# Kernel tuning notes

Measured on AMD Instinct MI355X. Metric: run time of the kernel, lower is better.

## Reference

```python
import math
import jax, jax.numpy as jnp
from jax import lax
import numpy as np

D_MODEL = 1024
BATCH = 1
SEQ = 16384
DEPTH = 4

GRID_W = 64
CTX_LEN = 256
CHUNK = 64
N_BRANCH = 3
BRANCH_W = D_MODEL // 2
NORM_EPS = 1e-6
RW_HEAD = 64
RW_HEADS = BRANCH_W // RW_HEAD
RW_DECAY_LORA = 64
RW_A_LORA = 64
RW_G_LORA = 128
RW_GN_EPS = 64e-5
GLA_HEADS = 4
GLA_DK = 64
GLA_DV = BRANCH_W // GLA_HEADS
GLA_GATE_LORA = 16
GLA_GATE_NORM = 16.0
GDN_HEADS = 4
GDN_HEAD = BRANCH_W // GDN_HEADS
GDN_CONV = 5
MLP_HIDDEN = 4 * D_MODEL
RW_COLS = 3 * BRANCH_W + 2 * RW_DECAY_LORA + 2 * RW_A_LORA + RW_G_LORA
GLA_COLS = 2 * GLA_HEADS * GLA_DK + 2 * BRANCH_W + 2 * GLA_GATE_LORA
GDN_COLS = 4 * BRANCH_W + 4 * GDN_HEADS
GATE_COLS = N_BRANCH * D_MODEL
IN_COLS = RW_COLS + GLA_COLS + GDN_COLS + GATE_COLS


def _split(t, sizes):
    return jnp.split(t, np.cumsum(sizes)[:-1].tolist(), axis=-1)


def rmsnorm(t, g):
    tf = t.astype(jnp.float32)
    tf = tf * lax.rsqrt(jnp.mean(tf * tf, axis=-1, keepdims=True) + NORM_EPS)
    return (tf * g.astype(jnp.float32)).astype(t.dtype)


def l2norm(t):
    tf = t.astype(jnp.float32)
    return tf * lax.rsqrt(jnp.sum(tf * tf, axis=-1, keepdims=True) + 1e-12)


def seg_flip(t, n_ctx):
    return jnp.concatenate([jnp.flip(t[:, :n_ctx], 1), jnp.flip(t[:, n_ctx:], 1)], axis=1)


def dir_stack(t_fwd, t_bwd, n_ctx):
    return jnp.stack([t_fwd, seg_flip(t_bwd, n_ctx)], axis=0)


def dir_pair(t, n_ctx):
    return dir_stack(t[:, :, 0], t[:, :, 1], n_ctx)


def dir_merge(o, n_ctx):
    return o[0] + seg_flip(o[1], n_ctx)


def _centred_dwconv(t, w):
    k = w.shape[0]
    pad = k // 2
    n = t.shape[1]
    tp = jnp.pad(t, ((0, 0), (pad, pad), (0, 0)))
    out = tp[:, 0:n] * w[0]
    for i in range(1, k):
        out = out + tp[:, i:i + n] * w[i]
    return out


def seg_dwconv(t, w, n_ctx):
    return jnp.concatenate([_centred_dwconv(t[:, :n_ctx], w), _centred_dwconv(t[:, n_ctx:], w)], axis=1)


def to_colmajor(t, n_ctx, rows):
    lat = t[:, n_ctx:]
    b, n = lat.shape[:2]
    tail = lat.shape[2:]
    lat = lat.reshape((b, rows, GRID_W) + tail).swapaxes(1, 2).reshape((b, n) + tail)
    return jnp.concatenate([t[:, :n_ctx], lat], axis=1)


def from_colmajor(t, n_ctx, rows):
    lat = t[:, n_ctx:]
    b, n = lat.shape[:2]
    tail = lat.shape[2:]
    lat = lat.reshape((b, GRID_W, rows) + tail).swapaxes(1, 2).reshape((b, n) + tail)
    return jnp.concatenate([t[:, :n_ctx], lat], axis=1)


def seg_modulate(t, n_ctx, shift_c, scale_c, shift_l, scale_l):
    tc = t[:, :n_ctx] * (1 + scale_c) + shift_c
    tl = t[:, n_ctx:] * (1 + scale_l[:, None]) + shift_l[:, None]
    return jnp.concatenate([tc, tl], axis=1)


def seg_gate(t, n_ctx, gate_c, gate_l):
    return jnp.concatenate([t[:, :n_ctx] * gate_c, t[:, n_ctx:] * gate_l[:, None]], axis=1)


def rwkv7_scan(r, w, k, v, kk, b):
    def step(s, inp):
        r_t, w_t, k_t, v_t, kk_t, b_t = inp
        sa = jnp.einsum('zbhvk,zbhk->zbhv', s, kk_t)
        s = s * w_t[..., None, :] - sa[..., :, None] * b_t[..., None, :] + v_t[..., :, None] * k_t[..., None, :]
        return s, jnp.einsum('zbhvk,zbhk->zbhv', s, r_t)
    nd, bsz, _, h, n = r.shape
    s0 = jnp.zeros((nd, bsz, h, n, n), jnp.float32)
    xs = tuple(jnp.moveaxis(t, 2, 0) for t in (r, w, k, v, kk, b))
    _, y = lax.scan(step, s0, xs)
    return jnp.moveaxis(y, 0, 2)


def gla_chunked(q, k, v, log_a):
    nd, bsz, L, h, dk = q.shape
    dv = v.shape[-1]
    n = L // CHUNK
    cs = lambda t: t.reshape(nd, bsz, n, CHUNK, h, t.shape[-1])
    q, k, v, log_a = cs(q), cs(k), cs(v), cs(log_a)
    bcum = jnp.cumsum(log_a, axis=3)
    b_end = bcum[:, :, :, -1:]
    q_dec = q * jnp.exp(bcum)
    k_inv = k * jnp.exp(-bcum)
    k_end = k * jnp.exp(b_end - bcum)
    causal = jnp.tril(jnp.ones((CHUNK, CHUNK), jnp.float32))
    att = jnp.einsum('zbnthk,zbnshk->zbnhts', q_dec, k_inv) * causal
    o_intra = jnp.einsum('zbnhts,zbnshv->zbnthv', att, v)
    decay_end = jnp.exp(b_end[:, :, :, 0])

    def step(s, inp):
        q_c, k_c, v_c, dec = inp
        o = jnp.einsum('zbthk,zbhkv->zbthv', q_c, s)
        s = s * dec[..., None] + jnp.einsum('zbshk,zbshv->zbhkv', k_c, v_c)
        return s, o
    s0 = jnp.zeros((nd, bsz, h, dk, dv), jnp.float32)
    xs = tuple(jnp.moveaxis(t, 2, 0) for t in (q_dec, k_end, v, decay_end))
    _, o_inter = lax.scan(step, s0, xs)
    return (o_intra + jnp.moveaxis(o_inter, 0, 2)).reshape(nd, bsz, L, h, dv)


def gated_delta_chunked(q, k, v, g, beta):
    nd, bsz, L, h, dk = q.shape
    dv = v.shape[-1]
    n = L // CHUNK
    heads_first = lambda t: jnp.moveaxis(t.reshape(nd, bsz, n, CHUNK, h, -1), 4, 3)
    q, k, v = heads_first(q), heads_first(k), heads_first(v)
    g = jnp.moveaxis(g.reshape(nd, bsz, n, CHUNK, h), 4, 3)
    beta = jnp.moveaxis(beta.reshape(nd, bsz, n, CHUNK, h), 4, 3)
    gam = jnp.cumsum(g, axis=-1)
    incl = jnp.tril(jnp.ones((CHUNK, CHUNK), bool))
    strict = jnp.tril(jnp.ones((CHUNK, CHUNK), bool), -1)
    diff = gam[..., :, None] - gam[..., None, :]
    decay = jnp.where(incl, jnp.exp(jnp.where(incl, diff, 0.0)), 0.0)
    kk = jnp.einsum('zbnhtk,zbnhsk->zbnhts', k, k)
    a_mat = jnp.eye(CHUNK, dtype=jnp.float32) + jnp.where(strict, beta[..., :, None] * kk * decay, 0.0)
    u = lax.linalg.triangular_solve(a_mat, beta[..., None] * v, left_side=True, lower=True, unit_diagonal=True)
    wk = lax.linalg.triangular_solve(a_mat, (beta * jnp.exp(gam))[..., None] * k, left_side=True, lower=True, unit_diagonal=True)
    qk = jnp.einsum('zbnhtk,zbnhsk->zbnhts', q, k) * decay
    q_dec = q * jnp.exp(gam)[..., None]
    k_end = k * jnp.exp(gam[..., -1:] - gam)[..., None]
    dec_end = jnp.exp(gam[..., -1])

    def step(s, inp):
        u_c, wk_c, qk_c, qd_c, ke_c, de_c = inp
        w_c = u_c - jnp.einsum('zbhsk,zbhkv->zbhsv', wk_c, s)
        o = jnp.einsum('zbhtk,zbhkv->zbhtv', qd_c, s) + jnp.einsum('zbhts,zbhsv->zbhtv', qk_c, w_c)
        s = s * de_c[..., None, None] + jnp.einsum('zbhsk,zbhsv->zbhkv', ke_c, w_c)
        return s, o
    s0 = jnp.zeros((nd, bsz, h, dk, dv), jnp.float32)
    xs = tuple(jnp.moveaxis(t, 2, 0) for t in (u, wk, qk, q_dec, k_end, dec_end))
    _, o = lax.scan(step, s0, xs)
    o = jnp.moveaxis(o, 0, 2)
    return jnp.moveaxis(o, 3, 4).reshape(nd, bsz, L, h, dv)


def rwkv7_branch(p, n_ctx, w0, w2, a0, a2, g2, k_k, k_a, r_k, ln_w, ln_b):
    bsz, L, _ = p.shape
    H, N = RW_HEADS, RW_HEAD
    f32 = jnp.float32
    r, k, v, wl, al, gl = _split(p, [BRANCH_W] * 3 + [2 * RW_DECAY_LORA, 2 * RW_A_LORA, RW_G_LORA])
    wl = wl.reshape(bsz, L, 2, RW_DECAY_LORA)
    al = al.reshape(bsz, L, 2, RW_A_LORA)
    w = -jax.nn.softplus(-(w0 + jnp.einsum('blze,zec->blzc', jnp.tanh(wl), w2))) - 0.5
    decay = jnp.exp(-jnp.exp(w.astype(f32)))
    a = jax.nn.sigmoid(a0 + jnp.einsum('blze,zec->blzc', al, a2)).astype(f32)
    g = jax.nn.sigmoid(gl) @ g2
    kk = l2norm((k * k_k).reshape(bsz, L, H, N))
    k_dir = (k[:, :, None] * (1 + (a - 1) * k_a)).reshape(bsz, L, 2, H, N)
    b_dir = kk[:, :, None] * a.reshape(bsz, L, 2, H, N)
    r_h = r.reshape(bsz, L, H, N).astype(f32)
    v_h = v.reshape(bsz, L, H, N).astype(f32)
    y = rwkv7_scan(dir_stack(r_h, r_h, n_ctx), dir_pair(decay.reshape(bsz, L, 2, H, N), n_ctx),
                   dir_pair(k_dir, n_ctx), dir_stack(v_h, v_h, n_ctx), dir_stack(kk, kk, n_ctx),
                   dir_pair(b_dir, n_ctx))
    y = dir_merge(y, n_ctx)
    mu = jnp.mean(y, axis=-1, keepdims=True)
    var = jnp.mean(jnp.square(y - mu), axis=-1, keepdims=True)
    y = (y - mu) * lax.rsqrt(var + RW_GN_EPS) * ln_w.reshape(H, N) + ln_b.reshape(H, N)
    bonus = jnp.einsum('blhn,blzhn,hn->blh', r_h, k_dir, r_k)[..., None] * v_h
    y = (y + bonus).reshape(bsz, L, BRANCH_W)
    return (y * g.astype(f32)).astype(p.dtype)


def gla_branch(p, n_ctx, rows, a2, ab, norm_g):
    bsz, L, _ = p.shape
    H, K, V = GLA_HEADS, GLA_DK, GLA_DV
    f32 = jnp.float32
    q, k, v, og, al = _split(p, [H * K, H * K, H * V, H * V, 2 * GLA_GATE_LORA])
    z = jnp.einsum('blze,zek->blzk', al.reshape(bsz, L, 2, GLA_GATE_LORA), a2) + ab
    log_a = (jax.nn.log_sigmoid(z.astype(f32)) / GLA_GATE_NORM).reshape(bsz, L, 2, H, K)
    q = q.reshape(bsz, L, H, K).astype(f32) * K ** -0.5
    k = k.reshape(bsz, L, H, K).astype(f32)
    v = v.reshape(bsz, L, H, V).astype(f32)
    q, k, v, log_a = (to_colmajor(t, n_ctx, rows) for t in (q, k, v, log_a))
    o = gla_chunked(dir_stack(q, q, n_ctx), dir_stack(k, k, n_ctx), dir_stack(v, v, n_ctx), dir_pair(log_a, n_ctx))
    o = from_colmajor(dir_merge(o, n_ctx), n_ctx, rows)
    o = rmsnorm(o, norm_g) * jax.nn.silu(og.reshape(bsz, L, H, V).astype(f32))
    return o.reshape(bsz, L, BRANCH_W).astype(p.dtype)


def gdn_branch(p, n_ctx, conv_w, a_log, dt_bias, norm_g):
    bsz, L, _ = p.shape
    H, K = GDN_HEADS, GDN_HEAD
    f32 = jnp.float32
    qkv, zg, a, b = _split(p, [3 * BRANCH_W, BRANCH_W, 2 * H, 2 * H])
    qkv = jax.nn.silu(seg_dwconv(qkv, conv_w, n_ctx))
    q, k, v = _split(qkv, [BRANCH_W] * 3)
    q = l2norm(q.reshape(bsz, L, H, K)) * K ** -0.5
    k = l2norm(k.reshape(bsz, L, H, K))
    v = v.reshape(bsz, L, H, K).astype(f32)
    g = -jnp.exp(a_log.astype(f32)) * jax.nn.softplus((a.reshape(bsz, L, 2, H) + dt_bias).astype(f32))
    beta = jax.nn.sigmoid(b.reshape(bsz, L, 2, H).astype(f32))
    o = gated_delta_chunked(dir_stack(q, q, n_ctx), dir_stack(k, k, n_ctx), dir_stack(v, v, n_ctx),
# ... rest of the reference not shown
```

## Files before the change

kernel.hip:

```cpp
#include <hip/hip_runtime.h>
#include <hip/hip_cooperative_groups.h>
#include <cstdio>
#include <cstdint>
namespace cg = cooperative_groups;

#define LAS __attribute__((address_space(3)))
typedef unsigned short bf16_t;
typedef short bf16x8 __attribute__((ext_vector_type(8)));
typedef float f32x4 __attribute__((ext_vector_type(4)));
typedef float f32x2 __attribute__((ext_vector_type(2)));
typedef unsigned u32x4 __attribute__((ext_vector_type(4)));
typedef unsigned u32x2 __attribute__((ext_vector_type(2)));

constexpr int L = 16640, NCTX = 256, NLAT = 16384, DM = 1024, BW = 512, DEPTH = 4;
constexpr int IN_COLS = 8624;
constexpr int NMAIN = 5888;
constexpr int NWIN = 8960;
constexpr int R_LD = 2048, PG_LD = 3840;
constexpr int GLA_Q = 0, GLA_K = 256, GLA_V = 512, GLA_OG = 1024, GLA_AL = 1536;
constexpr int GDN_QKV = 1568, GDN_ZG = 3104, GDN_A = 3616, GDN_B = 3624;
constexpr int YRW_COL = 1568;

constexpr size_t al256(size_t x) { return (x + 255) & ~(size_t)255; }
constexpr size_t OFF_MOD = 0;
// ... 407 lines not shown
#pragma unroll
            for (int i = 0; i < TT + 4; ++i) { const int rr = t0 - 2 + i; xv[i] = (rr >= 0 && rr < L) ? bf2f(PG[(size_t)rr * PG_LD + GDN_QKV + 1024 + c]) : 0.f; }
#pragma unroll
            for (int tt = 0; tt < TT; ++tt) { const int t = t0 + tt; float sv = 0.f;
#pragma unroll
                for (int i = 0; i < 5; ++i) { const int rr = t + i - 2; const bool ok_ = (rr >= 0) && (rr < L) && ((rr < NCTX) == (t < NCTX)); if (ok_) sv += xv[tt + i] * cwv[i]; }
                GDNC[(size_t)t * 1536 + 1024 + c] = f2bf(silu_(sv)); }
        }
        float oq[TT], ok[TT];
        {
            float cwq[5], cwk[5], xq[TT + 4], xk[TT + 4];
#pragma unroll
            for (int i = 0; i < 5; ++i) { cwq[i] = cw[i * 1536 + c]; cwk[i] = cw[i * 1536 + 512 + c]; }
#pragma unroll
            for (int i = 0; i < TT + 4; ++i) { const int rr = t0 - 2 + i;
                if (rr >= 0 && rr < L) { const bf16_t* rp = PG + (size_t)rr * PG_LD + GDN_QKV + c; xq[i] = bf2f(rp[0]); xk[i] = bf2f(rp[512]); } else { xq[i] = 0.f; xk[i] = 0.f; } }
#pragma unroll
            for (int tt = 0; tt < TT; ++tt) {
                const int t = t0 + tt; float sq = 0.f, sk = 0.f;
#pragma unroll
                for (int i = 0; i < 5; ++i) { const int rr = t + i - 2; const bool ok_ = (rr >= 0) && (rr < L) && ((rr < NCTX) == (t < NCTX));
                    if (ok_) { sq += xq[tt + i] * cwq[i]; sk += xk[tt + i] * cwk[i]; } }
                oq[tt] = silu_(sq); ok[tt] = silu_(sk);
                const float pq = wave_sum(oq[tt] * oq[tt]), pk = wave_sum(ok[tt] * ok[tt]);
                if ((tid & 63) == 0) { red[(tt * 8 + wave) * 2 + 0] = pq; red[(tt * 8 + wave) * 2 + 1] = pk; }
            }
        }
        __syncthreads();
#pragma unroll
        for (int tt = 0; tt < TT; ++tt) {
            const int w0i = (wave >> 1) * 2;
            const float ssq = red[(tt * 8 + w0i) * 2 + 0] + red[(tt * 8 + w0i + 1) * 2 + 0], ssk = red[(tt * 8 + w0i) * 2 + 1] + red[(tt * 8 + w0i + 1) * 2 + 1];
            bf16_t* gp = GDNC + (size_t)(t0 + tt) * 1536 + c;
            gp[0] = f2bf(oq[tt] * rsqrtf(ssq + 1e-12f) * 0.08838834764831845f); gp[512] = f2bf(ok[tt] * rsqrtf(ssk + 1e-12f));
        }
        if (tid < TT * 16) { const int tt = tid >> 4, j = tid & 15, t = t0 + tt;
            float o;
            if (j < 8) { const float a = bf2f(PG[(size_t)t * PG_LD + GDN_A + j]); o = __expf(-__expf(alog[j]) * softplus_(a + dtb[j])); }
            else o = sigmoid_(bf2f(PG[(size_t)t * PG_LD + GDN_B + (j - 8)]));
            GDNGB[t * 16 + j] = o; }
        __syncthreads();
    }
}
__device__ __forceinline__ void build_wl(const P& p, int l, int wg, int nwg) {
    const float* w2 = p.in[I_RWW2] + (size_t)l * 2 * 64 * 512; const float* a2 = p.in[I_RWA2] + (size_t)l * 2 * 64 * 512; const float* g2 = p.in[I_RWG2] + (size_t)l * 128 * 512;
    bf16_t* WL = (bf16_t*)(p.ws + OFF_WL);
    const int tid = otid();
    for (int it = wg * 512 + tid; it < 2560 * 64; it += nwg * 512) {
        const int kc = it / 2560, n = it - kc * 2560, k0 = kc * 8, blk = n >> 9, cc = n & 511;
        const float* src = nullptr; int kb = 0, kn = 0;
        if (blk == 0) { src = w2; kb = 0; kn = 64; } else if (blk == 1) { src = w2 + 64 * 512; kb = 64; kn = 64; }
        else if (blk == 2) { src = a2; kb = 128; kn = 64; } else if (blk == 3) { src = a2 + 64 * 512; kb = 192; kn = 64; }
        else { src = g2; kb = 256; kn = 128; }
        float v[8];
#pragma unroll
        for (int j = 0; j < 8; ++j) { const int k = k0 + j - kb; v[j] = (k >= 0 && k < kn) ? src[(size_t)k * 512 + cc] : 0.f; }
        u32x4 o; o[0] = pk2(v[0], v[1]); o[1] = pk2(v[2], v[3]); o[2] = pk2(v[4], v[5]); o[3] = pk2(v[6], v[7]);
        *(u32x4*)(WL + (size_t)n * 512 + k0) = o;
    }
}

constexpr int TB = 32, NBLK = L / TB;
__device__ __forceinline__ int tok_seq(int z, int j) { return z == 0 ? j : (j < NCTX ? NCTX - 1 - j : L - 1 - (j - NCTX)); }
__device__ __forceinline__ int tok_gla(int z, int j) {
    if (j < NCTX) return z == 0 ? j : NCTX - 1 - j;
    const int jj = j - NCTX, pp = z == 0 ? jj : NLAT - 1 - jj;
    return NCTX + (pp & 255) * 64 + (pp >> 8);
}

template <int NCW> struct ScanRole {
    bool cons, prod; int ct;
    __device__ __forceinline__ ScanRole(int tid) {
        const int w = tid >> 6, lane = tid & 63;
        if (NCW == 4) { cons = w < 4; prod = !cons; ct = tid & 255; }
        else { cons = w < 2; prod = (w & 2) != 0; ct = cons ? tid : ((((w >> 2) << 1) | (w & 1)) * 64 + lane); }
    }
};
__device__ __forceinline__ float rowpair_sum(float x) {
    const unsigned u = __float_as_uint(x); auto r = __builtin_amdgcn_permlane16_swap(u, u, false, false);
    return __uint_as_float(r[0]) + __uint_as_float(r[1]);
}
#define SCAN_BARRIER() asm volatile("s_waitcnt lgkmcnt(0)\n\ts_barrier" ::: "memory")
__device__ __forceinline__ float bfraw2f(unsigned short b) { return __uint_as_float(((unsigned)b) << 16); }

__device__ __forceinline__ void scan_rwkv(const P& p, int l, int unit, LAS unsigned char* lds) {
    const int z = unit >> 5, h = (unit >> 2) & 7, rq = unit & 3;
    const bf16_t* B = (const bf16_t*)(p.ws + OFF_B); bf16_t* Y = (bf16_t*)(p.ws + OFF_PG) + YRW_COL + z * 512 + h * 64 + rq * 16;
    const float* kaw = p.in[I_RWKA] + l * 512 + h * 64;
    LAS float* vec = (LAS float*)lds;
    LAS float* vv = vec + 2 * TB * 320;
    LAS float* yo = vv + 2 * TB * 16;
    const int tid = otid(); const ScanRole<4> role(tid); const int ct = role.ct; const bool prod = role.prod, cons = role.cons;
    unsigned short pr[8], pk[8], pkk[8], pa[8], pw[8], pv[2];
    const float kac = kaw[ct & 63];
    auto p_load = [&](int blk) {
#pragma unroll
        for (int i = 0; i < 8; ++i) { const int idx = ct + i * 256, s = idx >> 6, n = idx & 63; const int t = tok_seq(z, blk * TB + s);
            const bf16_t* bp = B + (size_t)t * 4096 + h * 64 + n;
            pr[i] = bp[0]; pk[i] = bp[512]; pkk[i] = bp[1536]; pa[i] = bp[2048 + z * 512]; pw[i] = bp[3072 + z * 512]; }
#pragma unroll
        for (int i = 0; i < 2; ++i) { const int idx = ct + i * 256, s = idx >> 4, r = idx & 15; const int t = tok_seq(z, blk * TB + s); pv[i] = B[(size_t)t * 4096 + 1024 + h * 64 + rq * 16 + r]; }
    };
    auto p_write = [&](int buf) {
#pragma unroll
        for (int i = 0; i < 8; ++i) { const int idx = ct + i * 256, s = idx >> 6, n = idx & 63;
            LAS float* d = vec + ((buf * TB + s) * 16 + (n >> 2)) * 20 + (n & 3);
            const float kk = bfraw2f(pkk[i]), a = bfraw2f(pa[i]);
            d[0] = kk; d[4] = 1.f - bfraw2f(pw[i]); d[8] = kk * a; d[12] = bfraw2f(pk[i]) * (1.f + (a - 1.f) * kac); d[16] = bfraw2f(pr[i]); }
#pragma unroll
        for (int i = 0; i < 2; ++i) vv[buf * TB * 16 + ct + i * 256] = bfraw2f(pv[i]);
    };
    auto p_yout = [&](int blk) {
        const int buf = blk & 1;
#pragma unroll
        for (int i = 0; i < 2; ++i) { const int idx = ct + i * 256, s = idx >> 4, r = idx & 15; const int t = tok_seq(z, blk * TB + s);
            Y[(size_t)t * PG_LD + r] = f2bf(yo[buf * TB * 16 + idx]); }
    };
    const int irow = (ct >> 4) & 15, ks = ct & 15;
    f32x2 S0 = (f32x2){0.f, 0.f}, S1 = S0;
    struct Vx { f32x4 kk, w, b, k, r; float v; };
    auto c_ld = [&](Vx& x, int buf, int s) {
        const LAS float* d = vec + ((buf * TB + s) * 16 + ks) * 20;
        x.kk = *(const LAS f32x4*)(d); x.w = *(const LAS f32x4*)(d + 4); x.b = *(const LAS f32x4*)(d + 8); x.k = *(const LAS f32x4*)(d + 12);
        x.r = *(const LAS f32x4*)(d + 16); x.v = vv[(buf * TB + s) * 16 + irow];
    };
    float sa = 0.f;
    auto c_step = [&](const Vx& x, const f32x4& kkn, int buf, int s) {
        const f32x2 vv2 = (f32x2){x.v, x.v}, nsa = (f32x2){-sa, -sa};
        S0 = S0 * (f32x2){x.w[0], x.w[1]} + (vv2 * (f32x2){x.k[0], x.k[1]} + nsa * (f32x2){x.b[0], x.b[1]});
        S1 = S1 * (f32x2){x.w[2], x.w[3]} + (vv2 * (f32x2){x.k[2], x.k[3]} + nsa * (f32x2){x.b[2], x.b[3]});
        const f32x2 y2 = S0 * (f32x2){x.r[0], x.r[1]} + S1 * (f32x2){x.r[2], x.r[3]};
        const f32x2 s2 = S0 * (f32x2){kkn[0], kkn[1]} + S1 * (f32x2){kkn[2], kkn[3]};
        float yp = y2[0] + y2[1], sp = s2[0] + s2[1];
        yp += dpp_<0xB1>(yp); sp += dpp_<0xB1>(sp); yp += dpp_<0x4E>(yp); sp += dpp_<0x4E>(sp);
        yp += dpp_<0x141>(yp); sp += dpp_<0x141>(sp); yp += dpp_<0x140>(yp); sp += dpp_<0x140>(sp);
        sa = sp;
        yo[(buf * TB + s) * 16 + irow] = yp;
    };
    if (prod) { p_load(0); p_write(0); p_load(1); }
    SCAN_BARRIER();
    for (int b = 0; b < NBLK; ++b) {
        if (prod) {
            if (b + 1 < NBLK) p_write((b + 1) & 1);
            if (b + 2 < NBLK) p_load(b + 2);
            if (b > 0) p_yout(b - 1);
        } else if (cons) {
            const int buf = b & 1;
            Vx xa, xb;
            c_ld(xa, buf, 0);
            { const f32x2 s2 = S0 * (f32x2){xa.kk[0], xa.kk[1]} + S1 * (f32x2){xa.kk[2], xa.kk[3]}; sa = reduce16(s2[0] + s2[1]); }
#pragma unroll
            for (int s = 0; s < TB; s += 2) {
                c_ld(xb, buf, s + 1); c_step(xa, xb.kk, buf, s);
                c_ld(xa, buf, s + 2);
                c_step(xb, xa.kk, buf, s + 1);
            }
        }
        SCAN_BARRIER();
    }
    if (prod) p_yout(NBLK - 1);
    SCAN_BARRIER();
}

__device__ __forceinline__ void scan_gla(const P& p, int l, int unit, LAS unsigned char* lds) {
    const int z = unit >> 4, h = (unit >> 2) & 3, cb = unit & 3;
    const bf16_t* PG = (const bf16_t*)(p.ws + OFF_PG); const bf16_t* GLAD = (const bf16_t*)(p.ws + OFF_GLAD);
    bf16_t* O = (bf16_t*)(p.ws + OFF_R) + z * 512 + h * 128 + cb * 32;
    LAS float* vec = (LAS float*)lds;
    LAS float* vv = vec + 2 * TB * 192;
    LAS float* yo = vv + 2 * TB * 32;
    const int tid = otid(); const ScanRole<4> role(tid); const int ct = role.ct; const bool prod = role.prod, cons = role.cons;
    unsigned short pq[8], pk[8], pa[8], pv[4];
    auto p_load = [&](int blk) {
#pragma unroll
        for (int i = 0; i < 8; ++i) { const int idx = ct + i * 256, s = idx >> 6, n = idx & 63; const int t = tok_gla(z, blk * TB + s);
            const bf16_t* bp = PG + (size_t)t * PG_LD + h * 64 + n;
            pq[i] = bp[GLA_Q]; pk[i] = bp[GLA_K]; pa[i] = GLAD[(size_t)t * 512 + z * 256 + h * 64 + n]; }
#pragma unroll
        for (int i = 0; i < 4; ++i) { const int idx = ct + i * 256, s = idx >> 5, r = idx & 31; const int t = tok_gla(z, blk * TB + s);
            pv[i] = PG[(size_t)t * PG_LD + GLA_V + h * 128 + cb * 32 + r]; }
    };
    auto p_write = [&](int buf) {
#pragma unroll
        for (int i = 0; i < 8; ++i) { const int idx = ct + i * 256, s = idx >> 6, n = idx & 63;
            LAS float* d = vec + ((buf * TB + s) * 8 + (n >> 3)) * 24 + (n & 7);
            d[0] = bfraw2f(pq[i]) * 0.125f; d[8] = bfraw2f(pk[i]); d[16] = 1.f - bfraw2f(pa[i]); }
#pragma unroll
        for (int i = 0; i < 4; ++i) vv[buf * TB * 32 + ct + i * 256] = bfraw2f(pv[i]);
    };
    auto p_yout = [&](int blk) {
        const int buf = blk & 1;
#pragma unroll
        for (int i = 0; i < 4; ++i) { const int idx = ct + i * 256, s = idx >> 5, r = idx & 31; const int t = tok_gla(z, blk * TB + s);
            O[(size_t)t * R_LD + r] = f2bf(yo[buf * TB * 32 + idx]); }
    };
    const int icol = (ct >> 3) & 31, ks = ct & 7;
    f32x2 S[4];
#pragma unroll
    for (int j = 0; j < 4; ++j) S[j] = (f32x2){0.f, 0.f};
    struct Vx { f32x4 q0, q1, k0, k1, a0, a1; float v; };
    auto c_ld = [&](Vx& x, int buf, int s) {
        const LAS float* d = vec + ((buf * TB + s) * 8 + ks) * 24;
        x.q0 = *(const LAS f32x4*)(d); x.q1 = *(const LAS f32x4*)(d + 4); x.k0 = *(const LAS f32x4*)(d + 8); x.k1 = *(const LAS f32x4*)(d + 12);
        x.a0 = *(const LAS f32x4*)(d + 16); x.a1 = *(const LAS f32x4*)(d + 20); x.v = vv[(buf * TB + s) * 32 + icol];
    };
    auto c_upd = [&](const Vx& x) -> float {
        const f32x2 vv2 = (f32x2){x.v, x.v};
        S[0] = S[0] * (f32x2){x.a0[0], x.a0[1]} + vv2 * (f32x2){x.k0[0], x.k0[1]};
        S[1] = S[1] * (f32x2){x.a0[2], x.a0[3]} + vv2 * (f32x2){x.k0[2], x.k0[3]};
        S[2] = S[2] * (f32x2){x.a1[0], x.a1[1]} + vv2 * (f32x2){x.k1[0], x.k1[1]};
        S[3] = S[3] * (f32x2){x.a1[2], x.a1[3]} + vv2 * (f32x2){x.k1[2], x.k1[3]};
        const f32x2 y2 = (S[0] * (f32x2){x.q0[0], x.q0[1]} + S[1] * (f32x2){x.q0[2], x.q0[3]}) + (S[2] * (f32x2){x.q1[0], x.q1[1]} + S[3] * (f32x2){x.q1[2], x.q1[3]});
        return y2[0] + y2[1];
    };
    if (prod) { p_load(0); p_write(0); p_load(1); }
    SCAN_BARRIER();
    for (int b = 0; b < NBLK; ++b) {
        if (prod) {
            if (b + 1 < NBLK) p_write((b + 1) & 1);
            if (b + 2 < NBLK) p_load(b + 2);
            if (b > 0) p_yout(b - 1);
        } else if (cons) {
            const int buf = b & 1;
            Vx xa, xb;
            c_ld(xa, buf, 0);
#pragma unroll
            for (int s = 0; s < TB; s += 2) {
                c_ld(xb, buf, s + 1);
                float ya = c_upd(xa);
                c_ld(xa, buf, s + 2);
                float yb = c_upd(xb);
                ya += dpp_<0xB1>(ya); yb += dpp_<0xB1>(yb); ya += dpp_<0x4E>(ya); yb += dpp_<0x4E>(yb); ya += dpp_<0x141>(ya); yb += dpp_<0x141>(yb);
                yo[(buf * TB + s) * 32 + icol] = ya; yo[(buf * TB + s + 1) * 32 + icol] = yb;
            }
        }
        SCAN_BARRIER();
    }
    if (prod) p_yout(NBLK - 1);
    SCAN_BARRIER();
}

__device__ __forceinline__ void scan_gdn(const P& p, int l, int unit, LAS unsigned char* lds) {
    const int z = unit >> 6, h = (unit >> 4) & 3, cb = unit & 15;
    const bf16_t* GDNC = (const bf16_t*)(p.ws + OFF_GDNC); const float* GDNGB = (const float*)(p.ws + OFF_GDNGB);
    bf16_t* O = (bf16_t*)(p.ws + OFF_R) + 1024 + z * 512 + h * 128 + cb * 8;
    LAS float* vec = (LAS float*)lds;
    LAS float* vv = vec + 2 * TB * 384;
    LAS float* sc = vv + 2 * TB * 8;
    LAS float* yo = sc + 2 * TB * 2;
    const int tid = otid(); const ScanRole<4> role(tid); const int ct = role.ct; const bool prod = role.prod, cons = role.cons;
    unsigned short pq[16], pk[16], pv; float psc = 0.f;
    auto p_load = [&](int blk) {
#pragma unroll
        for (int i = 0; i < 16; ++i) { const int idx = ct + i * 256, s = idx >> 7, n = idx & 127; const int t = tok_seq(z, blk * TB + s);
            const bf16_t* bp = GDNC + (size_t)t * 1536 + h * 128 + n;
            pq[i] = bp[0]; pk[i] = bp[512]; }
        { const int s = ct >> 3, r = ct & 7; const int t = tok_seq(z, blk * TB + s); pv = GDNC[(size_t)t * 1536 + 1024 + h * 128 + cb * 8 + r]; }
        if (ct < 64) { const int s = ct >> 1, w = ct & 1; const int t = tok_seq(z, blk * TB + s); psc = GDNGB[t * 16 + w * 8 + z * 4 + h]; }
    };
    auto p_write = [&](int buf) {
#pragma unroll
        for (int i = 0; i < 16; ++i) { const int idx = ct + i * 256, s = idx >> 7, n = idx & 127;
            LAS float* d = vec + ((buf * TB + s) * 32 + (n >> 2)) * 12 + (n & 3);
            d[0] = bfraw2f(pq[i]); d[4] = bfraw2f(pk[i]); }
        vv[buf * TB * 8 + ct] = bfraw2f(pv);
        if (ct < 64) sc[buf * TB * 2 + ct] = psc;
    };
    auto p_yout = [&](int blk) {
        const int buf = blk & 1; const int s = ct >> 3, r = ct & 7; const int t = tok_seq(z, blk * TB + s);
        O[(size_t)t * R_LD + r] = f2bf(yo[buf * TB * 8 + ct]);
    };
    const int icol = (ct >> 5) & 7, ks = ct & 31;
    f32x2 S0 = (f32x2){0.f, 0.f}, S1 = S0;
    struct Vx { f32x4 q, k; float v; f32x2 gb; };
    auto c_ld = [&](Vx& x, int buf, int s) {
        const LAS float* d = vec + ((buf * TB + s) * 32 + ks) * 12;
        x.q = *(const LAS f32x4*)(d); x.k = *(const LAS f32x4*)(d + 4);
        x.v = vv[(buf * TB + s) * 8 + icol]; x.gb = *(const LAS f32x2*)(sc + (buf * TB + s) * 2);
    };
    float dd = 0.f;
    auto c_step = [&](const Vx& x, const f32x4& kn, int buf, int s) {
        const float eg = x.gb[0];
        const float cc = x.gb[1] * (x.v - eg * dd);
        const f32x2 eg2 = (f32x2){eg, eg}, cc2 = (f32x2){cc, cc};
        S0 = S0 * eg2 + cc2 * (f32x2){x.k[0], x.k[1]};
        S1 = S1 * eg2 + cc2 * (f32x2){x.k[2], x.k[3]};
        const f32x2 y2 = S0 * (f32x2){x.q[0], x.q[1]} + S1 * (f32x2){x.q[2], x.q[3]};
        const f32x2 d2 = S0 * (f32x2){kn[0], kn[1]} + S1 * (f32x2){kn[2], kn[3]};
        float yp = y2[0] + y2[1], dp = d2[0] + d2[1];
        yp += dpp_<0xB1>(yp); dp += dpp_<0xB1>(dp); yp += dpp_<0x4E>(yp); dp += dpp_<0x4E>(dp);
        yp += dpp_<0x141>(yp); dp += dpp_<0x141>(dp); yp += dpp_<0x140>(yp); dp += dpp_<0x140>(dp);
        dp = rowpair_sum(dp); yp = rowpair_sum(yp);
        dd = dp;
        yo[(buf * TB + s) * 8 + icol] = yp;
    };
    if (prod) { p_load(0); p_write(0); p_load(1); }
    SCAN_BARRIER();
    for (int b = 0; b < NBLK; ++b) {
        if (prod) {
            if (b + 1 < NBLK) p_write((b + 1) & 1);
            if (b + 2 < NBLK) p_load(b + 2);
            if (b > 0) p_yout(b - 1);
        } else if (cons) {
            const int buf = b & 1;
            Vx xa, xb;
            c_ld(xa, buf, 0);
            { const f32x2 d2 = S0 * (f32x2){xa.k[0], xa.k[1]} + S1 * (f32x2){xa.k[2], xa.k[3]}; dd = rowpair_sum(reduce16(d2[0] + d2[1])); }
#pragma unroll
            for (int s = 0; s < TB; s += 2) {
                c_ld(xb, buf, s + 1); c_step(xa, xb.k, buf, s);
                c_ld(xa, buf, s + 2);
                c_step(xb, xa.k, buf, s + 1);
            }
        }
        SCAN_BARRIER();
    }
    if (prod) p_yout(NBLK - 1);
    SCAN_BARRIER();
}

__device__ __forceinline__ void phase_post(const P& p, int l, LAS unsigned char* lds) {
    const bf16_t* PG = (const bf16_t*)(p.ws + OFF_PG); const bf16_t* Rb = (const bf16_t*)(p.ws + OFF_R); const bf16_t* B = (const bf16_t*)(p.ws + OFF_B);
    const bf16_t* RWG = (const bf16_t*)(p.ws + OFF_RWG);
    bf16_t* YC = (bf16_t*)(p.ws + OFF_GDNC);
    const int tid = otid(), wave = tid >> 6, c = tid;
    const float lnw = p.in[I_RWLNW][l * 512 + c], lnb = p.in[I_RWLNB][l * 512 + c], kac = p.in[I_RWKA][l * 512 + c], rkc = p.in[I_RWRK][l * 512 + c];
    const float gng = p.in[I_GLANG][l * 128 + (c & 127)], dng = p.in[I_GDNNG][l * 128 + (c & 127)];
    LAS float* red = (LAS float*)lds;
    for (int tile = blockIdx.x; tile < L / TT; tile += gridDim.x) {
        const int t0 = tile * TT;
        float og[TT], od[TT];
#pragma unroll
        for (int tt = 0; tt < TT; ++tt) {
            const int t = t0 + tt;
            const float y = bf2f(PG[(size_t)t * PG_LD + YRW_COL + c]) + bf2f(PG[(size_t)t * PG_LD + YRW_COL + 512 + c]);
            const float mean = wave_sum(y) * (1.f / 64.f);
            const float dy = y - mean;
            const float var = wave_sum(dy * dy) * (1.f / 64.f);
            const float yn = dy * rsqrtf(var + 64e-5f) * lnw + lnb;
            const bf16_t* bp = B + (size_t)t * 4096 + c;
            const float v = bf2f(bp[1024]), rr_ = bf2f(bp[0]), kk_ = bf2f(bp[512]), az0 = bf2f(bp[2048]), az1 = bf2f(bp[2560]);
            const float bon = wave_sum(rr_ * rkc * (kk_ * (1.f + (az0 - 1.f) * kac) + kk_ * (1.f + (az1 - 1.f) * kac)));
            const float o = (yn + bon * v) * bf2f(RWG[(size_t)t * 512 + c]);
            YC[(size_t)t * 512 + c] = f2bf(o);
            og[tt] = bf2f(Rb[(size_t)t * R_LD + c]) + bf2f(Rb[(size_t)t * R_LD + 512 + c]);
            od[tt] = bf2f(Rb[(size_t)t * R_LD + 1024 + c]) + bf2f(Rb[(size_t)t * R_LD + 1536 + c]);
            const float pg_ = wave_sum(og[tt] * og[tt]), pd_ = wave_sum(od[tt] * od[tt]);
            if ((tid & 63) == 0) { red[(tt * 8 + wave) * 2 + 0] = pg_; red[(tt * 8 + wave) * 2 + 1] = pd_; }
        }
        __syncthreads();
#pragma unroll
        for (int tt = 0; tt < TT; ++tt) {
            const int t = t0 + tt, w0i = (wave >> 1) * 2;
            const float sg = red[(tt * 8 + w0i) * 2 + 0] + red[(tt * 8 + w0i + 1) * 2 + 0], sd = red[(tt * 8 + w0i) * 2 + 1] + red[(tt * 8 + w0i + 1) * 2 + 1];
            const float gate_g = silu_(bf2f(PG[(size_t)t * PG_LD + GLA_OG + c])), gate_d = silu_(bf2f(PG[(size_t)t * PG_LD + GDN_ZG + c]));
            YC[(size_t)L * 512 + (size_t)t * 512 + c] = f2bf(og[tt] * rsqrtf(sg * (1.f / 128.f) + 1e-6f) * gng * gate_g);
            YC[(size_t)2 * L * 512 + (size_t)t * 512 + c] = f2bf(od[tt] * rsqrtf(sd * (1.f / 128.f) + 1e-6f) * dng * gate_d);
        }
        __syncthreads();
    }
}

__device__ __forceinline__ void phase_final(const P& p) {
    const float* H = (const float*)(p.ws + OFF_H); const float* gamma = p.in[I_FINALG];
    const int tid_ = otid(); const int wave = tid_ >> 6, lane = tid_ & 63;
    for (int row = blockIdx.x * 8 + wave; row < NLAT; row += gridDim.x * 8) {
        const float* src = H + (size_t)(row + NCTX) * 1024;
        f32x4 v[4]; float ss = 0.f;
#pragma unroll
        for (int j = 0; j < 4; ++j) { v[j] = *(const f32x4*)(src + j * 256 + lane * 4); ss += (v[j][0] * v[j][0] + v[j][1] * v[j][1]) + (v[j][2] * v[j][2] + v[j][3] * v[j][3]); }
        ss = wave_sum(ss);
        const float rstd = rsqrtf(ss * (1.f / 1024.f) + 1e-6f);
#pragma unroll
        for (int j = 0; j < 4; ++j) { const int col = j * 256 + lane * 4; const f32x4 g = *(const f32x4*)(gamma + col);
            *(f32x4*)(p.out + (size_t)row * 1024 + col) = v[j] * rstd * g; }
    }
}


#define XB_TMO      128
#define XB_XCNT(j)  (256  + 64 * (j))
#define XB_XSUB(j)  (1280 + 64 * (j))
#define XB_XGEN(j)  (2304 + 64 * (j))
#define XB_TOP      3328
#define XB_TOPGEN   3392
#define XCD_BAR_WORDS 3456
#define XB_SPIN_CAP (1u << 18)
__device__ __forceinline__ unsigned xb_ld(unsigned* p)              { return __hip_atomic_load(p, __ATOMIC_RELAXED, __HIP_MEMORY_SCOPE_AGENT); }
__device__ __forceinline__ unsigned xb_add(unsigned* p, unsigned v) { return __hip_atomic_fetch_add(p, v, __ATOMIC_RELAXED, __HIP_MEMORY_SCOPE_AGENT); }
__device__ __forceinline__ unsigned xb_xcc_id() { return (unsigned)__builtin_amdgcn_s_getreg((3 << 11) | 20) & 0xFu; }
#define XB_SPIN(cond, bar) do { unsigned _sp = 0; while (cond) { __builtin_amdgcn_s_sleep(1); \
    if ((++_sp & 255u) == 0u) { if (xb_ld(&(bar)[XB_TMO])) break; if (_sp > XB_SPIN_CAP) { atomicAdd(&(bar)[XB_TMO], 1u); break; } } } } while (0)
struct XcdBarrier { unsigned* bar; unsigned x; volatile LAS unsigned* st; };
__device__ __forceinline__ XcdBarrier xcd_barrier_post(unsigned* bar, volatile LAS unsigned* st) {
    XcdBarrier b; b.bar = bar; b.x = xb_xcc_id(); b.st = st;
    if (threadIdx.x == 0) (void)xb_add(&bar[XB_XCNT(b.x)], 1u);
    return b;
}
__device__ __forceinline__ void xcd_barrier_complete(unsigned* bar, unsigned x, unsigned& nloc, unsigned& nx) {
    const unsigned G = gridDim.x * gridDim.y * gridDim.z;
    unsigned sum, cnt, mine, sp = 0u;
    for (;;) {
        sum = 0u; cnt = 0u; mine = 0u;
#pragma unroll
        for (unsigned j = 0; j < 16; ++j) { const unsigned c = xb_ld(&bar[XB_XCNT(j)]); sum += c; cnt += (c > 0u) ? 1u : 0u; mine = (j == x) ? c : mine; }
        if (sum == G) break;
        __builtin_amdgcn_s_sleep(1);
        if ((++sp & 255u) == 0u) { if (xb_ld(&bar[XB_TMO])) break; if (sp > XB_SPIN_CAP) { atomicAdd(&bar[XB_TMO], 1u); break; } }
    }
    nloc = mine > 0u ? mine : 1u; nx = cnt > 0u ? cnt : 1u;
}
__device__ __forceinline__ void xcd_barrier(const XcdBarrier& b) {
    asm volatile("s_waitcnt vmcnt(0)" ::: "memory");
    __syncthreads();
    if (threadIdx.x == 0) {
        unsigned* bar = b.bar;
        __builtin_amdgcn_s_waitcnt(0);
        unsigned nloc = b.st[0], nx = b.st[1];
        if (nloc == 0u) { xcd_barrier_complete(bar, b.x, nloc, nx); b.st[0] = nloc; b.st[1] = nx; }
        const unsigned old = xb_add(&bar[XB_XSUB(b.x)], 1u);
        const unsigned gen = old / nloc;
        if (old + 1u == (gen + 1u) * nloc) {
            __builtin_amdgcn_fence(__ATOMIC_RELEASE, "agent");
            asm volatile("s_waitcnt vmcnt(0)" ::: "memory");
            const unsigned og = xb_add(&bar[XB_TOP], 1u);
            const unsigned tg = og / nx;
            if (og + 1u == (tg + 1u) * nx) xb_add(&bar[XB_TOPGEN], 1u);
            else XB_SPIN(xb_ld(&bar[XB_TOPGEN]) == tg, bar);
            __builtin_amdgcn_fence(__ATOMIC_ACQUIRE, "agent");
            xb_add(&bar[XB_XGEN(b.x)], 1u);
            asm volatile("s_waitcnt vmcnt(0)" ::: "memory");
        } else {
            XB_SPIN(xb_ld(&bar[XB_XGEN(b.x)]) == gen, bar);
            __builtin_amdgcn_fence(__ATOMIC_ACQUIRE, "agent");
            asm volatile("s_waitcnt vmcnt(0)" ::: "memory");
        }
    }
    __syncthreads();
}

__global__ void __launch_bounds__(512, 2) fwd_megakernel(P p) {
    extern __shared__ __attribute__((aligned(16))) unsigned char shm_raw[];
// ... 122 lines not shown
```

Baseline: 13.81 ms.

## Vectorize scan producer loads and defer partial-sum reduction; rewrite post phase per-wave

The RWKV, GLA and GDN scan producers now load four bf16 values at a time and write float4 LDS entries, where before they did scalar loads and stores. The consumers skip the last cross-lane DPP reduction steps for the output and store partial sums into a widened yo buffer, and the producer's yout step finishes the sum. The post phase now handles one token per wave with 8 channels per lane, using 16-byte loads and stores and in-register reductions instead of the block-wide shared-memory reduction and syncthreads. The aim is to cut memory instructions and shorten the consumer's critical path, but yo now needs more LDS, which may overflow the existing allocation if it was not resized.

```diff
diff --git a/kernel.hip b/kernel.hip
--- a/kernel.hip
+++ b/kernel.hip
@@ -513,6 +513,7 @@
 }
 #define SCAN_BARRIER() asm volatile("s_waitcnt lgkmcnt(0)\n\ts_barrier" ::: "memory")
 __device__ __forceinline__ float bfraw2f(unsigned short b) { return __uint_as_float(((unsigned)b) << 16); }
+__device__ __forceinline__ f32x4 bf4(u32x2 r) { return (f32x4){__uint_as_float(r[0] << 16), __uint_as_float(r[0] & 0xffff0000u), __uint_as_float(r[1] << 16), __uint_as_float(r[1] & 0xffff0000u)}; }
 
 __device__ __forceinline__ void scan_rwkv(const P& p, int l, int unit, LAS unsigned char* lds) {
     const int z = unit >> 5, h = (unit >> 2) & 7, rq = unit & 3;
@@ -522,22 +523,23 @@
     LAS float* vv = vec + 2 * TB * 320;
     LAS float* yo = vv + 2 * TB * 16;
     const int tid = otid(); const ScanRole<4> role(tid); const int ct = role.ct; const bool prod = role.prod, cons = role.cons;
-    unsigned short pr[8], pk[8], pkk[8], pa[8], pw[8], pv[2];
-    const float kac = kaw[ct & 63];
+    u32x2 pr[2], pk[2], pkk[2], pa[2], pw[2]; unsigned short pv[2];
+    const f32x4 kac4 = *(const f32x4*)(kaw + (ct & 15) * 4);
     auto p_load = [&](int blk) {
 #pragma unroll
-        for (int i = 0; i < 8; ++i) { const int idx = ct + i * 256, s = idx >> 6, n = idx & 63; const int t = tok_seq(z, blk * TB + s);
-            const bf16_t* bp = B + (size_t)t * 4096 + h * 64 + n;
-            pr[i] = bp[0]; pk[i] = bp[512]; pkk[i] = bp[1536]; pa[i] = bp[2048 + z * 512]; pw[i] = bp[3072 + z * 512]; }
+        for (int i = 0; i < 2; ++i) { const int idx = ct + i * 256, s = idx >> 4, n4 = idx & 15; const int t = tok_seq(z, blk * TB + s);
+            const bf16_t* bp = B + (size_t)t * 4096 + h * 64 + n4 * 4;
+            pr[i] = *(const u32x2*)(bp); pk[i] = *(const u32x2*)(bp + 512); pkk[i] = *(const u32x2*)(bp + 1536); pa[i] = *(const u32x2*)(bp + 2048 + z * 512); pw[i] = *(const u32x2*)(bp + 3072 + z * 512); }
 #pragma unroll
         for (int i = 0; i < 2; ++i) { const int idx = ct + i * 256, s = idx >> 4, r = idx & 15; const int t = tok_seq(z, blk * TB + s); pv[i] = B[(size_t)t * 4096 + 1024 + h * 64 + rq * 16 + r]; }
     };
     auto p_write = [&](int buf) {
 #pragma unroll
-        for (int i = 0; i < 8; ++i) { const int idx = ct + i * 256, s = idx >> 6, n = idx & 63;
-            LAS float* d = vec + ((buf * TB + s) * 16 + (n >> 2)) * 20 + (n & 3);
-            const float kk = bfraw2f(pkk[i]), a = bfraw2f(pa[i]);
-            d[0] = kk; d[4] = 1.f - bfraw2f(pw[i]); d[8] = kk * a; d[12] = bfraw2f(pk[i]) * (1.f + (a - 1.f) * kac); d[16] = bfraw2f(pr[i]); }
+        for (int i = 0; i < 2; ++i) { const int idx = ct + i * 256, s = idx >> 4, n4 = idx & 15;
+            LAS float* d = vec + ((buf * TB + s) * 16 + n4) * 20;
+            const f32x4 kk = bf4(pkk[i]), a = bf4(pa[i]);
+            *(LAS f32x4*)(d) = kk; *(LAS f32x4*)(d + 4) = 1.f - bf4(pw[i]); *(LAS f32x4*)(d + 8) = kk * a;
+            *(LAS f32x4*)(d + 12) = bf4(pk[i]) * ((a - 1.f) * kac4 + 1.f); *(LAS f32x4*)(d + 16) = bf4(pr[i]); }
 #pragma unroll
         for (int i = 0; i < 2; ++i) vv[buf * TB * 16 + ct + i * 256] = bfraw2f(pv[i]);
     };
@@ -545,7 +547,8 @@
         const int buf = blk & 1;
 #pragma unroll
         for (int i = 0; i < 2; ++i) { const int idx = ct + i * 256, s = idx >> 4, r = idx & 15; const int t = tok_seq(z, blk * TB + s);
-            Y[(size_t)t * PG_LD + r] = f2bf(yo[buf * TB * 16 + idx]); }
+            const f32x4 y0 = *(const LAS f32x4*)(yo + (buf * TB * 16 + idx) * 8), y1 = *(const LAS f32x4*)(yo + (buf * TB * 16 + idx) * 8 + 4);
+            Y[(size_t)t * PG_LD + r] = f2bf(((y0[0] + y0[1]) + (y0[2] + y0[3])) + ((y1[0] + y1[1]) + (y1[2] + y1[3]))); }
     };
     const int irow = (ct >> 4) & 15, ks = ct & 15;
     f32x2 S0 = (f32x2){0.f, 0.f}, S1 = S0;
@@ -563,10 +566,10 @@
         const f32x2 y2 = S0 * (f32x2){x.r[0], x.r[1]} + S1 * (f32x2){x.r[2], x.r[3]};
         const f32x2 s2 = S0 * (f32x2){kkn[0], kkn[1]} + S1 * (f32x2){kkn[2], kkn[3]};
         float yp = y2[0] + y2[1], sp = s2[0] + s2[1];
-        yp += dpp_<0xB1>(yp); sp += dpp_<0xB1>(sp); yp += dpp_<0x4E>(yp); sp += dpp_<0x4E>(sp);
-        yp += dpp_<0x141>(yp); sp += dpp_<0x141>(sp); yp += dpp_<0x140>(yp); sp += dpp_<0x140>(sp);
+        yp += dpp_<0xB1>(yp); sp += dpp_<0xB1>(sp); sp += dpp_<0x4E>(sp);
+        sp += dpp_<0x141>(sp); sp += dpp_<0x140>(sp);
         sa = sp;
-        yo[(buf * TB + s) * 16 + irow] = yp;
+        yo[((buf * TB + s) * 16 + irow) * 8 + (ks >> 1)] = yp;
     };
     if (prod) { p_load(0); p_write(0); p_load(1); }
     SCAN_BARRIER();
@@ -623,7 +626,8 @@
         const int buf = blk & 1;
 #pragma unroll
         for (int i = 0; i < 4; ++i) { const int idx = ct + i * 256, s = idx >> 5, r = idx & 31; const int t = tok_gla(z, blk * TB + s);
-            O[(size_t)t * R_LD + r] = f2bf(yo[buf * TB * 32 + idx]); }
+            const f32x4 y0 = *(const LAS f32x4*)(yo + (buf * TB * 32 + idx) * 4);
+            O[(size_t)t * R_LD + r] = f2bf((y0[0] + y0[1]) + (y0[2] + y0[3])); }
     };
     const int icol = (ct >> 3) & 31, ks = ct & 7;
     f32x2 S[4];
@@ -661,8 +665,8 @@
                 float ya = c_upd(xa);
                 c_ld(xa, buf, s + 2);
                 float yb = c_upd(xb);
-                ya += dpp_<0xB1>(ya); yb += dpp_<0xB1>(yb); ya += dpp_<0x4E>(ya); yb += dpp_<0x4E>(yb); ya += dpp_<0x141>(ya); yb += dpp_<0x141>(yb);
-                yo[(buf * TB + s) * 32 + icol] = ya; yo[(buf * TB + s + 1) * 32 + icol] = yb;
+                ya += dpp_<0xB1>(ya); yb += dpp_<0xB1>(yb);
+                yo[((buf * TB + s) * 32 + icol) * 4 + (ks >> 1)] = ya; yo[((buf * TB + s + 1) * 32 + icol) * 4 + (ks >> 1)] = yb;
             }
         }
         SCAN_BARRIER();
@@ -680,26 +684,27 @@
     LAS float* sc = vv + 2 * TB * 8;
     LAS float* yo = sc + 2 * TB * 2;
     const int tid = otid(); const ScanRole<4> role(tid); const int ct = role.ct; const bool prod = role.prod, cons = role.cons;
-    unsigned short pq[16], pk[16], pv; float psc = 0.f;
+    u32x2 pq[4], pk[4]; unsigned short pv; float psc = 0.f;
     auto p_load = [&](int blk) {
 #pragma unroll
-        for (int i = 0; i < 16; ++i) { const int idx = ct + i * 256, s = idx >> 7, n = idx & 127; const int t = tok_seq(z, blk * TB + s);
-            const bf16_t* bp = GDNC + (size_t)t * 1536 + h * 128 + n;
-            pq[i] = bp[0]; pk[i] = bp[512]; }
+        for (int i = 0; i < 4; ++i) { const int idx = ct + i * 256, s = idx >> 5, n4 = idx & 31; const int t = tok_seq(z, blk * TB + s);
+            const bf16_t* bp = GDNC + (size_t)t * 1536 + h * 128 + n4 * 4;
+            pq[i] = *(const u32x2*)(bp); pk[i] = *(const u32x2*)(bp + 512); }
         { const int s = ct >> 3, r = ct & 7; const int t = tok_seq(z, blk * TB + s); pv = GDNC[(size_t)t * 1536 + 1024 + h * 128 + cb * 8 + r]; }
         if (ct < 64) { const int s = ct >> 1, w = ct & 1; const int t = tok_seq(z, blk * TB + s); psc = GDNGB[t * 16 + w * 8 + z * 4 + h]; }
     };
     auto p_write = [&](int buf) {
 #pragma unroll
-        for (int i = 0; i < 16; ++i) { const int idx = ct + i * 256, s = idx >> 7, n = idx & 127;
-            LAS float* d = vec + ((buf * TB + s) * 32 + (n >> 2)) * 12 + (n & 3);
-            d[0] = bfraw2f(pq[i]); d[4] = bfraw2f(pk[i]); }
+        for (int i = 0; i < 4; ++i) { const int idx = ct + i * 256, s = idx >> 5, n4 = idx & 31;
+            LAS float* d = vec + ((buf * TB + s) * 32 + n4) * 12;
+            *(LAS f32x4*)(d) = bf4(pq[i]); *(LAS f32x4*)(d + 4) = bf4(pk[i]); }
         vv[buf * TB * 8 + ct] = bfraw2f(pv);
         if (ct < 64) sc[buf * TB * 2 + ct] = psc;
     };
     auto p_yout = [&](int blk) {
         const int buf = blk & 1; const int s = ct >> 3, r = ct & 7; const int t = tok_seq(z, blk * TB + s);
-        O[(size_t)t * R_LD + r] = f2bf(yo[buf * TB * 8 + ct]);
+        const f32x4 y0 = *(const LAS f32x4*)(yo + (buf * TB * 8 + ct) * 8), y1 = *(const LAS f32x4*)(yo + (buf * TB * 8 + ct) * 8 + 4);
+        O[(size_t)t * R_LD + r] = f2bf(((y0[0] + y0[1]) + (y0[2] + y0[3])) + ((y1[0] + y1[1]) + (y1[2] + y1[3])));
     };
     const int icol = (ct >> 5) & 7, ks = ct & 31;
     f32x2 S0 = (f32x2){0.f, 0.f}, S1 = S0;
@@ -720,10 +725,10 @@
         const f32x2 d2 = S0 * (f32x2){kn[0], kn[1]} + S1 * (f32x2){kn[2], kn[3]};
         float yp = y2[0] + y2[1], dp = d2[0] + d2[1];
         yp += dpp_<0xB1>(yp); dp += dpp_<0xB1>(dp); yp += dpp_<0x4E>(yp); dp += dpp_<0x4E>(dp);
-        yp += dpp_<0x141>(yp); dp += dpp_<0x141>(dp); yp += dpp_<0x140>(yp); dp += dpp_<0x140>(dp);
-        dp = rowpair_sum(dp); yp = rowpair_sum(yp);
+        dp += dpp_<0x141>(dp); dp += dpp_<0x140>(dp);
+        dp = rowpair_sum(dp);
         dd = dp;
-        yo[(buf * TB + s) * 8 + icol] = yp;
+        yo[((buf * TB + s) * 8 + icol) * 8 + (ks >> 2)] = yp;
     };
     if (prod) { p_load(0); p_write(0); p_load(1); }
     SCAN_BARRIER();
@@ -750,45 +755,68 @@
     SCAN_BARRIER();
 }
 
+__device__ __forceinline__ void unpack8(const u32x4 r, float (&f)[8]) {
+#pragma unroll
+    for (int j = 0; j < 4; ++j) { f[2 * j] = __uint_as_float(r[j] << 16); f[2 * j + 1] = __uint_as_float(r[j] & 0xffff0000u); }
+}
+__device__ __forceinline__ u32x4 pack8(const float (&f)[8]) { u32x4 o; o[0] = pk2(f[0], f[1]); o[1] = pk2(f[2], f[3]); o[2] = pk2(f[4], f[5]); o[3] = pk2(f[6], f[7]); return o; }
 __device__ __forceinline__ void phase_post(const P& p, int l, LAS unsigned char* lds) {
     const bf16_t* PG = (const bf16_t*)(p.ws + OFF_PG); const bf16_t* Rb = (const bf16_t*)(p.ws + OFF_R); const bf16_t* B = (const bf16_t*)(p.ws + OFF_B);
     const bf16_t* RWG = (const bf16_t*)(p.ws + OFF_RWG);
     bf16_t* YC = (bf16_t*)(p.ws + OFF_GDNC);
-    const int tid = otid(), wave = tid >> 6, c = tid;
-    const float lnw = p.in[I_RWLNW][l * 512 + c], lnb = p.in[I_RWLNB][l * 512 + c], kac = p.in[I_RWKA][l * 512 + c], rkc = p.in[I_RWRK][l * 512 + c];
-    const float gng = p.in[I_GLANG][l * 128 + (c & 127)], dng = p.in[I_GDNNG][l * 128 + (c & 127)];
-    LAS float* red = (LAS float*)lds;
-    for (int tile = blockIdx.x; tile < L / TT; tile += gridDim.x) {
-        const int t0 = tile * TT;
-        float og[TT], od[TT];
-#pragma unroll
-        for (int tt = 0; tt < TT; ++tt) {
-            const int t = t0 + tt;
-            const float y = bf2f(PG[(size_t)t * PG_LD + YRW_COL + c]) + bf2f(PG[(size_t)t * PG_LD + YRW_COL + 512 + c]);
-            const float mean = wave_sum(y) * (1.f / 64.f);
-            const float dy = y - mean;
-            const float var = wave_sum(dy * dy) * (1.f / 64.f);
-            const float yn = dy * rsqrtf(var + 64e-5f) * lnw + lnb;
-            const bf16_t* bp = B + (size_t)t * 4096 + c;
-            const float v = bf2f(bp[1024]), rr_ = bf2f(bp[0]), kk_ = bf2f(bp[512]), az0 = bf2f(bp[2048]), az1 = bf2f(bp[2560]);
-            const float bon = wave_sum(rr_ * rkc * (kk_ * (1.f + (az0 - 1.f) * kac) + kk_ * (1.f + (az1 - 1.f) * kac)));
-            const float o = (yn + bon * v) * bf2f(RWG[(size_t)t * 512 + c]);
-            YC[(size_t)t * 512 + c] = f2bf(o);
-            og[tt] = bf2f(Rb[(size_t)t * R_LD + c]) + bf2f(Rb[(size_t)t * R_LD + 512 + c]);
-            od[tt] = bf2f(Rb[(size_t)t * R_LD + 1024 + c]) + bf2f(Rb[(size_t)t * R_LD + 1536 + c]);
-            const float pg_ = wave_sum(og[tt] * og[tt]), pd_ = wave_sum(od[tt] * od[tt]);
-            if ((tid & 63) == 0) { red[(tt * 8 + wave) * 2 + 0] = pg_; red[(tt * 8 + wave) * 2 + 1] = pd_; }
-        }
-        __syncthreads();
-#pragma unroll
-        for (int tt = 0; tt < TT; ++tt) {
-            const int t = t0 + tt, w0i = (wave >> 1) * 2;
-            const float sg = red[(tt * 8 + w0i) * 2 + 0] + red[(tt * 8 + w0i + 1) * 2 + 0], sd = red[(tt * 8 + w0i) * 2 + 1] + red[(tt * 8 + w0i + 1) * 2 + 1];
-            const float gate_g = silu_(bf2f(PG[(size_t)t * PG_LD + GLA_OG + c])), gate_d = silu_(bf2f(PG[(size_t)t * PG_LD + GDN_ZG + c]));
-            YC[(size_t)L * 512 + (size_t)t * 512 + c] = f2bf(og[tt] * rsqrtf(sg * (1.f / 128.f) + 1e-6f) * gng * gate_g);
-            YC[(size_t)2 * L * 512 + (size_t)t * 512 + c] = f2bf(od[tt] * rsqrtf(sd * (1.f / 128.f) + 1e-6f) * dng * gate_d);
-        }
-        __syncthreads();
+    const int tid = otid(), wave = tid >> 6, lane = tid & 63, c0 = lane * 8;
+    float lnw[8], lnb[8], kac[8], rkc[8], gng[8], dng[8];
+#pragma unroll
+    for (int j = 0; j < 8; ++j) { lnw[j] = p.in[I_RWLNW][l * 512 + c0 + j]; lnb[j] = p.in[I_RWLNB][l * 512 + c0 + j]; kac[j] = p.in[I_RWKA][l * 512 + c0 + j]; rkc[j] = p.in[I_RWRK][l * 512 + c0 + j];
+        gng[j] = p.in[I_GLANG][l * 128 + ((c0 + j) & 127)]; dng[j] = p.in[I_GDNNG][l * 128 + ((c0 + j) & 127)]; }
+#pragma unroll 1
+    for (int t = blockIdx.x * 8 + wave; t < L; t += gridDim.x * 8) {
+        const bf16_t* pgr = PG + (size_t)t * PG_LD; const bf16_t* br = B + (size_t)t * 4096 + c0; const bf16_t* rr = Rb + (size_t)t * R_LD + c0;
+        const u32x4 qy0 = *(const u32x4*)(pgr + YRW_COL + c0), qy1 = *(const u32x4*)(pgr + YRW_COL + 512 + c0);
+        const u32x4 qr = *(const u32x4*)(br), qk = *(const u32x4*)(br + 512), qv = *(const u32x4*)(br + 1024), qa0 = *(const u32x4*)(br + 2048), qa1 = *(const u32x4*)(br + 2560);
+        const u32x4 qg = *(const u32x4*)(RWG + (size_t)t * 512 + c0);
+        const u32x4 qo0 = *(const u32x4*)(rr), qo1 = *(const u32x4*)(rr + 512), qd0 = *(const u32x4*)(rr + 1024), qd1 = *(const u32x4*)(rr + 1536);
+        const u32x4 qog = *(const u32x4*)(pgr + GLA_OG + c0), qzg = *(const u32x4*)(pgr + GDN_ZG + c0);
+        float a[8], b[8], o[8];
+        unpack8(qy0, a); unpack8(qy1, b);
+        float s = 0.f;
+#pragma unroll
+        for (int j = 0; j < 8; ++j) { a[j] += b[j]; s += a[j]; }
+        const float mean = reduce8(s) * (1.f / 64.f);
+        float s2 = 0.f;
+#pragma unroll
+        for (int j = 0; j < 8; ++j) { a[j] -= mean; s2 += a[j] * a[j]; }
+        const float rstd = rsqrtf(reduce8(s2) * (1.f / 64.f) + 64e-5f);
+        {
+            float r[8], k[8], z0[8], z1[8];
+            unpack8(qr, r); unpack8(qk, k); unpack8(qa0, z0); unpack8(qa1, z1);
+            float sb = 0.f;
+#pragma unroll
+            for (int j = 0; j < 8; ++j) sb += r[j] * rkc[j] * (k[j] * (1.f + (z0[j] - 1.f) * kac[j]) + k[j] * (1.f + (z1[j] - 1.f) * kac[j]));
+            const float bon = reduce8(sb);
+            unpack8(qv, r); unpack8(qg, k);
+#pragma unroll
+            for (int j = 0; j < 8; ++j) o[j] = (a[j] * rstd * lnw[j] + lnb[j] + bon * r[j]) * k[j];
+            *(u32x4*)(YC + (size_t)t * 512 + c0) = pack8(o);
+        }
+        unpack8(qo0, a); unpack8(qo1, b);
+        s = 0.f;
+#pragma unroll
+        for (int j = 0; j < 8; ++j) { a[j] += b[j]; s += a[j] * a[j]; }
+        float rs = rsqrtf(reduce16(s) * (1.f / 128.f) + 1e-6f);
+        unpack8(qog, b);
+#pragma unroll
+        for (int j = 0; j < 8; ++j) o[j] = a[j] * rs * gng[j] * silu_(b[j]);
+        *(u32x4*)(YC + (size_t)L * 512 + (size_t)t * 512 + c0) = pack8(o);
+        unpack8(qd0, a); unpack8(qd1, b);
+        s = 0.f;
+#pragma unroll
+        for (int j = 0; j < 8; ++j) { a[j] += b[j]; s += a[j] * a[j]; }
+        rs = rsqrtf(reduce16(s) * (1.f / 128.f) + 1e-6f);
+        unpack8(qzg, b);
+#pragma unroll
+        for (int j = 0; j < 8; ++j) o[j] = a[j] * rs * dng[j] * silu_(b[j]);
+        *(u32x4*)(YC + (size_t)2 * L * 512 + (size_t)t * 512 + c0) = pack8(o);
     }
 }
 
```

After: 12.00 ms. 1.15x faster.
